# Kernel optimization log

Hardware: AMD Instinct MI355X
Metric: run time of the kernel (lower is better)

Reference implementation:

```python
"""One layer of a bidirectional hybrid encoder with parallel head groups (Hymba-style).

A single pre-RMSNorm mixer sub-layer per layer. One combined input projection feeds two head groups:
  * group A: grouped-query softmax attention, 8 query heads / 2 kv heads, head_dim 128, per-head
    RMS-normalised q/k (QK-norm), 2-D axial rotary positions over a GRID_W-wide token grid,
    bidirectional, evaluated in 128-query blocks; output multiplied by a SiLU gate path.
  * group B: bidirectional mLSTM matrix memory, 4 heads (qk dim 128, v dim 256), exponential input
    gate, sigmoid forget gate, running-max stabiliser, chunkwise-parallel form; one scan per
    direction with separate gate parameters, directions summed, sigmoid output gate, per-head
    RMS norm, then a SiLU gate path.
Group outputs are concatenated and passed through one output projection back to the residual.

Inputs:  x_prompt (BATCH, SEQ, D_MODEL), x_sample (DEC_BATCH, DEC_SEQ, D_MODEL), weights stacked over DEPTH.
Outputs: (y_prompt (BATCH, SEQ, D_MODEL), y_sample (DEC_BATCH, DEC_SEQ, D_MODEL)).
"""
import math
import jax, jax.numpy as jnp
from jax import lax

D_MODEL = 2048
BATCH = 8
SEQ = 2048
DEPTH = 1
DEC_BATCH = 16
DEC_SEQ = 2048

D_MIX = 2048
ATTN_HEADS = 8
ATTN_KV_HEADS = 2
ATTN_HEAD_DIM = 128
ATTN_WIDTH = ATTN_HEADS * ATTN_HEAD_DIM
KV_WIDTH = ATTN_KV_HEADS * ATTN_HEAD_DIM
MLSTM_HEADS = 4
MLSTM_QK_DIM = 128
MLSTM_V_DIM = 256
MLSTM_QK_WIDTH = MLSTM_HEADS * MLSTM_QK_DIM
MLSTM_WIDTH = MLSTM_HEADS * MLSTM_V_DIM
N_GATE_COLS = 4 * MLSTM_HEADS
GRID_W = 64
ROPE_THETA = 10000.0
Q_BLOCK = 128
CHUNK = 128
EPS = 1e-6
IN_SPLITS = (ATTN_WIDTH, KV_WIDTH, KV_WIDTH, ATTN_WIDTH,
             MLSTM_QK_WIDTH, MLSTM_QK_WIDTH, MLSTM_WIDTH, MLSTM_WIDTH, MLSTM_WIDTH,
             N_GATE_COLS)
D_IN_PROJ = ATTN_WIDTH + 2 * KV_WIDTH + ATTN_WIDTH + 2 * MLSTM_QK_WIDTH + 3 * MLSTM_WIDTH + N_GATE_COLS


def rmsnorm(x, g):
    xf = x.astype(jnp.float32)
    y = xf * lax.rsqrt(jnp.mean(xf * xf, axis=-1, keepdims=True) + EPS) * g.astype(jnp.float32)
    return y.astype(x.dtype)


def axial_rope_tables(S):
    rows = S // GRID_W
    row = jnp.repeat(jnp.arange(rows), GRID_W).astype(jnp.float32)
    col = jnp.tile(jnp.arange(GRID_W), rows).astype(jnp.float32)
    nf = ATTN_HEAD_DIM // 4
    inv = 1.0 / (ROPE_THETA ** (jnp.arange(nf, dtype=jnp.float32) / nf))
    ang_r = row[:, None] * inv
    ang_c = col[:, None] * inv
    ang = jnp.concatenate([ang_r, ang_r, ang_c, ang_c], axis=-1)
    return jnp.cos(ang), jnp.sin(ang)


def apply_axial_rope(x, cos, sin):
    q = ATTN_HEAD_DIM // 4
    x1, x2, x3, x4 = x[..., :q], x[..., q:2 * q], x[..., 2 * q:3 * q], x[..., 3 * q:]
    rot = jnp.concatenate([-x2, x1, -x4, x3], axis=-1)
    return x * cos[None, :, None, :] + rot * sin[None, :, None, :]


def blocked_gqa_attention(q, k, v):
    B, S, H, D = q.shape
    G = H // ATTN_KV_HEADS
    nblk = S // Q_BLOCK
    scale = 1.0 / math.sqrt(D)
    qb = q.reshape(B, nblk, Q_BLOCK, ATTN_KV_HEADS, G, D).transpose(1, 0, 2, 3, 4, 5)

    def one_block(qi):
        s = jnp.einsum('bqkgd,bskd->bkgqs', qi, k) * scale
        p = jax.nn.softmax(s, axis=-1)
        return jnp.einsum('bkgqs,bskd->bqkgd', p, v)

    o = lax.map(one_block, qb)
    return o.transpose(1, 0, 2, 3, 4, 5).reshape(B, S, H * D)


def mlstm_chunkwise(q, k, v, i_pre, logf):
    B, H, S, dk = q.shape
    dv = v.shape[-1]
    nc = S // CHUNK

    def to_chunks(a):
        return jnp.moveaxis(a.reshape(a.shape[:2] + (nc, CHUNK) + a.shape[3:]), 2, 0)

    qc, kc, vc, ic, fc = (to_chunks(a) for a in (q, k, v, i_pre, logf))
    mask = jnp.tril(jnp.ones((CHUNK, CHUNK), dtype=bool))

    def step(carry, inp):
        C, n, m = carry
        qq, kk, vv, ii, ff = inp
        b = jnp.cumsum(ff, axis=-1)
        g = b[..., -1]
        a = b[..., :, None] - b[..., None, :] + ii[..., None, :]
        a = jnp.where(mask, a, -jnp.inf)
        inter = b + m[..., None]
        m_t = jnp.maximum(inter, jnp.max(a, axis=-1))
        w = jnp.exp(a - m_t[..., None])
        si = jnp.exp(inter - m_t)
        qk = jnp.einsum('bhtd,bhsd->bhts', qq, kk) * w
        num = jnp.einsum('bhts,bhsv->bhtv', qk, vv) + si[..., None] * jnp.einsum('bhtd,bhdv->bhtv', qq, C)
        den = jnp.sum(qk, axis=-1) + si * jnp.einsum('bhtd,bhd->bht', qq, n)
        h = num / jnp.maximum(jnp.abs(den), jnp.exp(-m_t))[..., None]
        e = g[..., None] - b + ii
        m_new = jnp.maximum(g + m, jnp.max(e, axis=-1))
        sc = jnp.exp(g + m - m_new)
        we = jnp.exp(e - m_new[..., None])
        C_new = sc[..., None, None] * C + jnp.einsum('bhs,bhsd,bhsv->bhdv', we, kk, vv)
        n_new = sc[..., None] * n + jnp.einsum('bhs,bhsd->bhd', we, kk)
        return (C_new, n_new, m_new), h

    init = (jnp.zeros((B, H, dk, dv), jnp.float32), jnp.zeros((B, H, dk), jnp.float32),
            jnp.zeros((B, H), jnp.float32))
    _, hs = lax.scan(step, init, (qc, kc, vc, ic, fc))
    return jnp.moveaxis(hs, 0, 2).reshape(B, H, S, dv)


def hybrid_layer(x, norm_g, w_in, b_gates, q_norm_g, k_norm_g, mlstm_norm_g, w_out):
    B, S, _ = x.shape
    f32 = jnp.float32
    h = rmsnorm(x, norm_g)
    proj = h @ w_in
    parts = []
    off = 0
    for size in IN_SPLITS:
        parts.append(proj[..., off:off + size])
        off += size
    aq, ak, av, az, mq, mk, mv, mo, mz, gates = parts

    cos, sin = axial_rope_tables(S)
    aq = rmsnorm(aq.reshape(B, S, ATTN_HEADS, ATTN_HEAD_DIM), q_norm_g).astype(f32)
    ak = rmsnorm(ak.reshape(B, S, ATTN_KV_HEADS, ATTN_HEAD_DIM), k_norm_g).astype(f32)
    av = av.reshape(B, S, ATTN_KV_HEADS, ATTN_HEAD_DIM).astype(f32)
    aq = apply_axial_rope(aq, cos, sin)
    ak = apply_axial_rope(ak, cos, sin)
    attn_out = blocked_gqa_attention(aq, ak, av).astype(x.dtype) * jax.nn.silu(az)

    g4 = (gates.astype(f32) + b_gates.astype(f32)).reshape(B, S, 4, MLSTM_HEADS)
    g4 = jnp.transpose(g4, (2, 0, 3, 1))
    i_f, f_f, i_b, f_b = g4[0], g4[1], g4[2], g4[3]
    mq = mq.astype(f32).reshape(B, S, MLSTM_HEADS, MLSTM_QK_DIM).transpose(0, 2, 1, 3) * (MLSTM_QK_DIM ** -0.5)
    mk = mk.astype(f32).reshape(B, S, MLSTM_HEADS, MLSTM_QK_DIM).transpose(0, 2, 1, 3)
    mv = mv.astype(f32).reshape(B, S, MLSTM_HEADS, MLSTM_V_DIM).transpose(0, 2, 1, 3)
    h_fwd = mlstm_chunkwise(mq, mk, mv, i_f, jax.nn.log_sigmoid(f_f))
    fl = lambda a: jnp.flip(a, axis=2)
    h_bwd = fl(mlstm_chunkwise(fl(mq), fl(mk), fl(mv), fl(i_b), fl(jax.nn.log_sigmoid(f_b))))
    hm = (h_fwd + h_bwd).transpose(0, 2, 1, 3)
    hm = jax.nn.sigmoid(mo.astype(f32)).reshape(B, S, MLSTM_HEADS, MLSTM_V_DIM) * hm
    hm = rmsnorm(hm, mlstm_norm_g.reshape(MLSTM_HEADS, MLSTM_V_DIM))
    mlstm_out = hm.reshape(B, S, MLSTM_WIDTH).astype(x.dtype) * jax.nn.silu(mz)

    y = jnp.concatenate([attn_out, mlstm_out], axis=-1) @ w_out
    return x + y.astype(x.dtype)


def trunk(x, norm_g, w_in, b_gates, q_norm_g, k_norm_g, mlstm_norm_g, w_out):
    for l in range(DEPTH):
        x = hybrid_layer(x, norm_g[l], w_in[l], b_gates[l], q_norm_g[l], k_norm_g[l],
                         mlstm_norm_g[l], w_out[l])
    return x


def setup_inputs(seed: int = 0) -> dict:
    key = jax.random.key(seed)
    ks = jax.random.split(key, 9)
    x_prompt = jax.random.normal(ks[0], (BATCH, SEQ, D_MODEL), jnp.float32)
    x_sample = jax.random.normal(ks[1], (DEC_BATCH, DEC_SEQ, D_MODEL), jnp.float32)
    norm_g = 1.0 + 0.02 * jax.random.normal(ks[2], (DEPTH, D_MODEL), jnp.float32)
    w_in = jax.random.normal(ks[3], (DEPTH, D_MODEL, D_IN_PROJ), jnp.float32) * (D_MODEL ** -0.5)
    fb = jnp.linspace(3.0, 6.0, MLSTM_HEADS, dtype=jnp.float32)
    zb = jnp.zeros((MLSTM_HEADS,), jnp.float32)
    gate_base = jnp.concatenate([zb, fb, zb, fb])
    b_gates = gate_base[None, :] + 0.1 * jax.random.normal(ks[4], (DEPTH, N_GATE_COLS), jnp.float32)
    q_norm_g = 1.0 + 0.02 * jax.random.normal(ks[5], (DEPTH, ATTN_HEAD_DIM), jnp.float32)
    k_norm_g = 1.0 + 0.02 * jax.random.normal(ks[6], (DEPTH, ATTN_HEAD_DIM), jnp.float32)
    mlstm_norm_g = 1.0 + 0.02 * jax.random.normal(ks[7], (DEPTH, MLSTM_WIDTH), jnp.float32)
    w_out = jax.random.normal(ks[8], (DEPTH, D_MIX, D_MODEL), jnp.float32) * (D_MIX ** -0.5)
    return {"x_prompt": x_prompt, "x_sample": x_sample, "norm_g": norm_g, "w_in": w_in,
            "b_gates": b_gates, "q_norm_g": q_norm_g, "k_norm_g": k_norm_g,
            "mlstm_norm_g": mlstm_norm_g, "w_out": w_out}


def reference(x_prompt, x_sample, norm_g, w_in, b_gates, q_norm_g, k_norm_g, mlstm_norm_g, w_out):
    y_prompt = trunk(x_prompt, norm_g, w_in, b_gates, q_norm_g, k_norm_g, mlstm_norm_g, w_out)
    y_sample = trunk(x_sample, norm_g, w_in, b_gates, q_norm_g, k_norm_g, mlstm_norm_g, w_out)
    return (y_prompt, y_sample)
```

## Files before the change

kernel.hip:

```cpp
#include <hip/hip_runtime.h>
#include <hip/hip_bf16.h>
#include <hip/hip_cooperative_groups.h>
#include <cstdio>
#include <cstdint>
#include <cmath>
namespace cg = cooperative_groups;

#ifndef HY_SEPARATE_ROPE
#define HY_SEPARATE_ROPE 0
#endif
#ifndef HY_SCHED_J
#define HY_SCHED_J 1
#endif
#ifndef HY_MLSTM_REF
#define HY_MLSTM_REF 0
#endif
#ifndef HY_N_LAUNCHES
#define HY_N_LAUNCHES 1
#endif

constexpr int SEQ = 2048, NSEQ = 24, NTOK = NSEQ * SEQ, TOK_PROMPT = 8 * SEQ, DM = 2048;
constexpr int NPROJ = 6672, NP256 = 6656;
constexpr float EPS = 1e-6f;

constexpr size_t MiB = 1u << 20;
constexpr size_t WS_CTL = 0, CTL_ZERO_BYTES = 1 * MiB;
constexpr int CW_BAR = 4096, CW_QUEUE = 8192;
constexpr size_t WS_ROPE = 1 * MiB;
constexpr size_t WS_W8T = 2 * MiB;
constexpr size_t WS_W1B = 14 * MiB;
constexpr size_t WS_WGT = 18 * MiB;
constexpr size_t WS_SW = 19 * MiB;
constexpr size_t WS_SA = 20 * MiB;
constexpr size_t WS_W2T = 30 * MiB;
constexpr size_t WS_GATES = 38 * MiB;
constexpr size_t WS_H = 42 * MiB;
constexpr size_t WS_HF = WS_H, WS_HB = WS_H + 96 * MiB;
constexpr size_t WS_MIX = 234 * MiB;
constexpr size_t DO_H8 = 0, DO_Q = 96 * MiB;
constexpr float QK8_SCALE = 16.f;
constexpr float A8_SCALE = 256.f, W8_SCALE = 512.f;
constexpr size_t WS_AK = 426 * MiB, WS_AV = 450 * MiB;
constexpr size_t WS_AZ = 474 * MiB;
constexpr size_t WS_MQ = 570 * MiB, WS_MK = 618 * MiB;
constexpr size_t WS_MV = 666 * MiB, WS_MO = 762 * MiB, WS_MZ = 858 * MiB;
constexpr size_t WS_END = 954 * MiB;

typedef unsigned short bf16;
__device__ __forceinline__ unsigned f2bf(float f) { unsigned u = __builtin_bit_cast(unsigned, f); return (u + 0x7fffu + ((u >> 16) & 1u)) >> 16; }
__device__ __forceinline__ unsigned pk2(float lo, float hi) { return f2bf(lo) | (f2bf(hi) << 16); }
__device__ __forceinline__ float bf2f(unsigned short b) { return __builtin_bit_cast(float, (unsigned)b << 16); }
__device__ __forceinline__ float bflo(unsigned w) { return __builtin_bit_cast(float, w << 16); }
__device__ __forceinline__ float bfhi(unsigned w) { return __builtin_bit_cast(float, w & 0xffff0000u); }
constexpr int NQA = 2560, NB0 = 2560, NB1 = 3584, NQ8 = 5632;
__device__ __forceinline__ unsigned pk4f8(float a, float b, float c, float d) {
    a = __builtin_fminf(__builtin_fmaxf(a, -448.f), 448.f); b = __builtin_fminf(__builtin_fmaxf(b, -448.f), 448.f); c = __builtin_fminf(__builtin_fmaxf(c, -448.f), 448.f); d = __builtin_fminf(__builtin_fmaxf(d, -448.f), 448.f);
    int w = 0; w = __builtin_amdgcn_cvt_pk_fp8_f32(a, b, w, false); w = __builtin_amdgcn_cvt_pk_fp8_f32(c, d, w, true); return (unsigned)w; }
__device__ __forceinline__ float log_sigmoid_f(float x) { return x >= 0.f ? -log1pf(expf(-x)) : x - log1pf(expf(x)); }
namespace pg8 {
#define PG8_LAS __attribute__((address_space(3)))
typedef unsigned short bf16_t;
typedef short bf16x8 __attribute__((ext_vector_type(8)));
typedef float f32x4 __attribute__((ext_vector_type(4)));
typedef unsigned u32x4 __attribute__((ext_vector_type(4)));
typedef int i32x4 __attribute__((ext_vector_type(4)));
constexpr int F8_TILES = 8;
constexpr int BM = 256, BK = 64, HALF = 128, HTB = HALF * BK * 2  , STAGE_BYTES = 8 * HTB, NXCD = 8, WGM = 8;

__host__ __device__ __forceinline__ int lds_byte(int r, int c) { const int st = (r >> 4) * 2 + (c >> 5), rr = r & 15, cc = c & 31, ob = rr * 64 + cc * 2; return st * 1024 + (ob ^ (((ob >> 9) & 1) << 5)); }
__host__ __device__ __forceinline__ void stage_rc(int b, int& R, int& C) { const int st = b / 1024, sb = b % 1024, swz = sb ^ (((sb >> 9) & 1) << 5); R = (st >> 1) * 16 + swz / 64; C = (st & 1) * 32 + (swz % 64) / 2; }
__host__ __device__ __forceinline__ int perm32(int rho) { const int n = rho >> 4, i = rho & 15; return 8 * (i >> 2) + 4 * n + (i & 3); }

// ... 51 lines not shown
#pragma unroll
                    for (int bj = 0; bj < 2; ++bj) { const f32x4 a = val(ai, bj, m, 0), b = val(ai, bj, m, 1);
                        float s = ((a[0] * a[0] + a[1] * a[1]) + (a[2] * a[2] + a[3] * a[3])) + ((b[0] * b[0] + b[1] * b[1]) + (b[2] * b[2] + b[3] * b[3]));
                        s += __shfl_xor(s, 16); s += __shfl_xor(s, 32);
                        if (fq == 0) xch[((ai * HALF + wr * 64 + m * 16 + fr) * 2 + bj) * 4 + wc] = s; }
            asm volatile("s_waitcnt lgkmcnt(0)" ::: "memory"); __builtin_amdgcn_s_barrier(); asm volatile("" ::: "memory");
            unsigned char* base = pn < 4 ? qb : ws + WS_AK; const int ldc = (pn < 4) ? 1024 : 256; const int colt = (pn < 4) ? pn * 256 : 0;
            PG8_LAS float* R = ropeL; const int j0 = 16 * (wc & 1) + 4 * fq;
#pragma unroll
            for (int ai = 0; ai < 2; ++ai)
#pragma unroll
                for (int m = 0; m < 4; ++m) { const int row = row0 + ai * HALF + m * 16; const int tl = row & (SEQ - 1); const int pos = (wc < 2) ? (tl >> 6) : (tl & 63);
                    const f32x4 cs0 = *(const PG8_LAS f32x4*)(R + (pos * 32 + j0) * 2), cs1 = *(const PG8_LAS f32x4*)(R + (pos * 32 + j0) * 2 + 4);
#pragma unroll
                    for (int bj = 0; bj < 2; ++bj) { const f32x4 pt = *(const PG8_LAS f32x4*)(xch + ((ai * HALF + wr * 64 + m * 16 + fr) * 2 + bj) * 4);
                        const float rstd = 1.f / sqrtf(((pt[0] + pt[1]) + (pt[2] + pt[3])) * (1.f / 128.f) + EPS);
                        const f32x4 y1 = val(ai, bj, m, 0) * rstd * g1, y2 = val(ai, bj, m, 1) * rstd * g2;
                        const float o10 = y1[0] * cs0[0] - y2[0] * cs0[1], o11 = y1[1] * cs0[2] - y2[1] * cs0[3], o12 = y1[2] * cs1[0] - y2[2] * cs1[1], o13 = y1[3] * cs1[2] - y2[3] * cs1[3];
                        const float o20 = y2[0] * cs0[0] + y1[0] * cs0[1], o21 = y2[1] * cs0[2] + y1[1] * cs0[3], o22 = y2[2] * cs1[0] + y1[2] * cs1[1], o23 = y2[3] * cs1[2] + y1[3] * cs1[3];
                        unsigned char* dst = base + (size_t)row * ldc + colt + bj * HALF + cb;
                        *(unsigned*)dst = pk4f8(o10 * QK8_SCALE, o11 * QK8_SCALE, o12 * QK8_SCALE, o13 * QK8_SCALE); *(unsigned*)(dst + 32) = pk4f8(o20 * QK8_SCALE, o21 * QK8_SCALE, o22 * QK8_SCALE, o23 * QK8_SCALE); } }
            return;
        }
        size_t off; int ldc, colt;
        if (pn < 4)       { off = 0; ldc = 1024; colt = pn * 256; }
        else if (pn == 4) { off = WS_AK;  ldc = 256;  colt = 0; }
        else if (pn == 5) { off = WS_AV;  ldc = 256;  colt = 0; }
        else if (pn < 10) { off = WS_AZ;  ldc = 1024; colt = (pn - 6) * 256; }
        else if (pn < 12) { off = WS_MQ;  ldc = 512;  colt = (pn - 10) * 256; }
        else if (pn < 14) { off = WS_MK;  ldc = 512;  colt = (pn - 12) * 256; }
        else if (pn < 18) { off = WS_MV;  ldc = 1024; colt = (pn - 14) * 256; }
        else if (pn < 22) { off = WS_MO;  ldc = 1024; colt = (pn - 18) * 256; }
        else              { off = WS_MZ;  ldc = 1024; colt = (pn - 22) * 256; }
        bf16_t* base = (bf16_t*)(pn < 4 ? qb : ws + off);
        const int col0 = colt + wc * 32 + 8 * fq;
#pragma unroll
        for (int ai = 0; ai < 2; ++ai)
#pragma unroll
            for (int m = 0; m < 4; ++m) { bf16_t* rowp = base + (size_t)(row0 + ai * HALF + m * 16) * ldc + col0;
#pragma unroll
                for (int bj = 0; bj < 2; ++bj) { const f32x4 v0 = val(ai, bj, m, 0), v1 = val(ai, bj, m, 1);
                    u32x4 w; w.x = cvt_pk_bf16(v0[0], v0[1]); w.y = cvt_pk_bf16(v0[2], v0[3]); w.z = cvt_pk_bf16(v1[0], v1[1]); w.w = cvt_pk_bf16(v1[2], v1[3]);
                    *(u32x4*)(rowp + bj * HALF) = w; } }
    }
};
struct EpiNull { static constexpr bool PERM = true, AFTER_DRAIN = false, PREFETCH = false; static constexpr int NSTORE = 0;
    __device__ __forceinline__ void operator()(const f32x4 (&acc)[2][2][4][2], const Unit& u, int wr, int wc, int fr, int fq) const {
#pragma unroll
        for (int ai = 0; ai < 2; ++ai)
#pragma unroll
            for (int bj = 0; bj < 2; ++bj)
#pragma unroll
                for (int m = 0; m < 4; ++m) asm volatile("" :: "v"(acc[ai][bj][m][0]), "v"(acc[ai][bj][m][1])); } };
struct EpiOut {
    static constexpr bool PERM = false, AFTER_DRAIN = false, PREFETCH = false; static constexpr int NSTORE = 32;
    const float* xp; const float* xs; float* out;
    __device__ __forceinline__ void operator()(const f32x4 (&acc)[2][2][4][2], const Unit& u, int wr, int wc, int fr, int fq) const {
        const int row0 = u.pm * BM + wr * 64 + fr; const int col0 = u.pn * BM + wc * 32 + 4 * fq;
        const bool pr = row0 < TOK_PROMPT; const float* xb = (pr ? xp : xs) + col0;
        const size_t xsub = pr ? 0 : (size_t)TOK_PROMPT * DM; float* ob = out + col0;
        f32x4 xr[4][4];
#define EPO_LOAD(g_) do { const size_t ro_ = (size_t)(row0 + ((g_) >> 2) * HALF + ((g_) & 3) * 16) * DM - xsub; \
            xr[(g_) & 3][0] = *(const f32x4*)(xb + ro_); xr[(g_) & 3][1] = *(const f32x4*)(xb + ro_ + 16); xr[(g_) & 3][2] = *(const f32x4*)(xb + ro_ + HALF); xr[(g_) & 3][3] = *(const f32x4*)(xb + ro_ + HALF + 16); } while (0)
        EPO_LOAD(0); EPO_LOAD(1); EPO_LOAD(2);
#pragma unroll
        for (int g = 0; g < 8; ++g) { if (g + 3 < 8) EPO_LOAD(g + 3);
// ... 116 lines not shown
#pragma unroll
                for (int m = 0; m < 4; ++m)
#pragma unroll
                    for (int n = 0; n < 2; ++n) { acc[a][b][m][n] = (f32x4){0.f, 0.f, 0.f, 0.f}; if constexpr (MODE != 0) asm volatile("" : "+v"(acc[a][b][m][n])); }
        cur = nxt; cA = nA; cB = nB; ++ui;
        if constexpr (ALIGN_EPI) { if (wr == 1) PG8_BAR; }
    }
    PG8_WAIT_V(0);
    if constexpr (!ALIGN_EPI) { if (wr == 0) PG8_BAR; }
    PG8_BAR;
    if constexpr (Epi::AFTER_DRAIN) { E.fused(acc, cur, wr, wc, fr, fq, lds, wid, lane); S.done(cur); }
#undef PG8_SA
#undef PG8_SB
#undef PG8_STAGE
#undef PG8_LDA
#undef PG8_LDB
#undef PG8_MMA
#undef PG8_MMAW_F8
#undef PG8_MMAW_BF
#undef PG8_MMA_F8
#undef PG8_MMA_I8
#undef PG8_MMA_BF
#undef PG8_CAT8
#undef PG8_WAIT_V
#undef PG8_WAIT_L
#undef PG8_BAR
#undef PG8_SCHED
}
}
namespace attn {
using bf16 = __hip_bfloat16;
constexpr int   D = 128, NW = 8, QBLK = 32, KVBLK = 64;
constexpr float SCALE = 0.088388347648318440f / (QK8_SCALE * QK8_SCALE);
constexpr float THR = 8.f;
constexpr int SDEPTH = 2;
constexpr int LDQ = 1024, LDK = 256, LDO = 4096, LDZ = 1024;
constexpr size_t SHM_V = KVBLK * D * 2, SHM_K = KVBLK * D, SHM_ATTN = 65536 + NW * 64 * 4;
using bf16x8 = __attribute__((ext_vector_type(8))) short;
using s16x4  = __attribute__((ext_vector_type(4))) short;
using f32x16 = __attribute__((ext_vector_type(16))) float;
using f32x8  = __attribute__((ext_vector_type(8))) float;
using u32x4  = __attribute__((ext_vector_type(4))) unsigned;
#define KSWZ(row, colB) ((row) * 128 + ((colB) ^ ((((row) >> 1) & 7) << 4)))
typedef int i32x8 __attribute__((ext_vector_type(8)));
typedef int i32x4a __attribute__((ext_vector_type(4)));
#define SBAR() __builtin_amdgcn_sched_barrier(0)
__device__ __forceinline__ int crow(int r, int hi) { return (r & 3) + 8 * (r >> 2) + 4 * hi; }
__device__ __forceinline__ unsigned cvtpk(float lo, float hi) {
  unsigned r; asm volatile("v_cvt_pk_bf16_f32 %0, %1, %2" : "=v"(r) : "v"(lo), "v"(hi)); return r;
}
template <typename TIn> struct Stage;
template <> struct Stage<bf16>  { using T = bf16x8;
  __device__ static __forceinline__ T ld8(const bf16* p) { return *reinterpret_cast<const bf16x8*>(p); }
  __device__ static __forceinline__ bf16x8 tobf(T x) { return x; } };
template <> struct Stage<float> { using T = f32x8;
  __device__ static __forceinline__ T ld8(const float* p) { return *reinterpret_cast<const f32x8*>(p); }
  __device__ static __forceinline__ bf16x8 tobf(T x) {
    u32x4 w = {cvtpk(x[0], x[1]), cvtpk(x[2], x[3]), cvtpk(x[4], x[5]), cvtpk(x[6], x[7])}; return *reinterpret_cast<bf16x8*>(&w); } };

__device__ __forceinline__ void partialSM(f32x16& p0, f32x16& p1, float& m_reg, float& mn, float& alpha) {
  constexpr float C = SCALE * 1.4426950408889634f;
  float pmax = p0[0]; for (int r = 1; r < 16; ++r) pmax = fmaxf(pmax, p0[r]); for (int r = 0; r < 16; ++r) pmax = fmaxf(pmax, p1[r]);
  { auto rr = __builtin_amdgcn_permlane32_swap(__float_as_uint(pmax), __float_as_uint(pmax), false, false);
    pmax = fmaxf(__uint_as_float(rr[0]), __uint_as_float(rr[1])); }
  if (__builtin_expect(__all(pmax - m_reg <= THR / SCALE), 1)) { mn = m_reg; alpha = 1.f; }
  else { mn = fmaxf(m_reg, pmax); alpha = __builtin_amdgcn_exp2f((m_reg - mn) * C); m_reg = mn; }
  float mnC = -mn * C;
  for (int r = 0; r < 16; ++r) p0[r] = fmaf(p0[r], C, mnC); for (int r = 0; r < 16; ++r) p1[r] = fmaf(p1[r], C, mnC);
  for (int r = 0; r < 16; ++r) p0[r] = __builtin_amdgcn_exp2f(p0[r]);
}
__device__ __forceinline__ void finishSM(f32x16& p0, f32x16& p1, float alpha, float& l_reg, bf16x8& pa0, bf16x8& pa1, bf16x8& pa2, bf16x8& pa3) {
  for (int r = 0; r < 16; ++r) p1[r] = __builtin_amdgcn_exp2f(p1[r]);
  float ps = 0; for (int r = 0; r < 16; ++r) ps += p0[r]; for (int r = 0; r < 16; ++r) ps += p1[r];
  { auto rr = __builtin_amdgcn_permlane32_swap(__float_as_uint(ps), __float_as_uint(ps), false, false);
    ps = __uint_as_float(rr[0]) + __uint_as_float(rr[1]); }
  l_reg = l_reg * alpha + ps;
#define PK4(P, BASE, OUT) do { unsigned a0 = cvtpk(P[BASE + 0], P[BASE + 1]), a1 = cvtpk(P[BASE + 2], P[BASE + 3]);   \
    unsigned b0 = cvtpk(P[BASE + 4], P[BASE + 5]), b1 = cvtpk(P[BASE + 6], P[BASE + 7]);                              \
    auto r0 = __builtin_amdgcn_permlane32_swap(a0, b0, false, false); auto r1 = __builtin_amdgcn_permlane32_swap(a1, b1, false, false); \
    u32x4 w = {r0[0], r1[0], r0[1], r1[1]}; OUT = *reinterpret_cast<bf16x8*>(&w); } while (0)
  PK4(p0, 0, pa0); PK4(p0, 8, pa1); PK4(p1, 0, pa2); PK4(p1, 8, pa3);
#undef PK4
}
__device__ __forceinline__ void qkt(f32x16& p0, f32x16& p1, const unsigned char* Ks, const i32x8* qf, int r32, int hi) {
  i32x8 ka[2], kb[2];
#pragma unroll
  for (int s = 0; s < 2; ++s) { const int cb = 64 * s + 32 * hi;
    const i32x4a a0 = *reinterpret_cast<const i32x4a*>(Ks + KSWZ(r32, cb)), a1 = *reinterpret_cast<const i32x4a*>(Ks + KSWZ(r32, cb + 16));
    const i32x4a b0 = *reinterpret_cast<const i32x4a*>(Ks + KSWZ(32 + r32, cb)), b1 = *reinterpret_cast<const i32x4a*>(Ks + KSWZ(32 + r32, cb + 16));
    ka[s] = __builtin_shufflevector(a0, a1, 0, 1, 2, 3, 4, 5, 6, 7); kb[s] = __builtin_shufflevector(b0, b1, 0, 1, 2, 3, 4, 5, 6, 7); }
  asm volatile("v_mfma_f32_32x32x64_f8f6f4 %0, %1, %2, 0" : "=&v"(p0) : "v"(ka[0]), "v"(qf[0]));
  asm volatile("v_mfma_f32_32x32x64_f8f6f4 %0, %1, %2, 0" : "=&v"(p1) : "v"(kb[0]), "v"(qf[0]));
  asm volatile("v_mfma_f32_32x32x64_f8f6f4 %0, %1, %2, %0" : "+v"(p0) : "v"(ka[1]), "v"(qf[1]));
  asm volatile("v_mfma_f32_32x32x64_f8f6f4 %0, %1, %2, %0\n\ts_nop 15\n\ts_nop 7" : "+v"(p1) : "v"(kb[1]), "v"(qf[1]));
}
__device__ __forceinline__ int v_st(int k, int c) { const int kk = (k & ~0xC) | ((k & 4) << 1) | ((k & 8) >> 1); return ((kk >> 3) * 4 + (c >> 5)) * 512 + ((kk & 7) * 32 + (c & 31)) * 2; }
__device__ __forceinline__ int v_rd_base(int lane) { return ((lane & 3) << 3) | (((lane >> 2) & 3) << 6) | (((lane >> 4) & 1) << 5) | (((lane >> 5) & 1) << 8); }
constexpr int v_rd_off(int d0, int ks, int half) { return d0 * 512 + ks * 4096 + half * 2048; }
template <int OFF> __device__ __forceinline__ s16x4 tr_read(int vb) {
  s16x4 r; asm volatile("ds_read_b64_tr_b16 %0, %1 offset:%2" : "=&v"(r) : "v"(vb), "i"(OFF) : "memory"); return r;
}
template <int D0> __device__ __forceinline__ void pv_one(f32x16& od, int vb, bf16x8 pa0, bf16x8 pa1, bf16x8 pa2, bf16x8 pa3) {
  const s16x4 l0 = tr_read<v_rd_off(D0, 0, 0)>(vb), h0 = tr_read<v_rd_off(D0, 0, 1)>(vb), l1 = tr_read<v_rd_off(D0, 1, 0)>(vb), h1 = tr_read<v_rd_off(D0, 1, 1)>(vb);
  const s16x4 l2 = tr_read<v_rd_off(D0, 2, 0)>(vb), h2 = tr_read<v_rd_off(D0, 2, 1)>(vb), l3 = tr_read<v_rd_off(D0, 3, 0)>(vb), h3 = tr_read<v_rd_off(D0, 3, 1)>(vb);
  asm volatile("s_waitcnt lgkmcnt(0)" ::: "memory"); SBAR();
#define PK(L, H) (bf16x8){L[0], L[1], L[2], L[3], H[0], H[1], H[2], H[3]}
  od = __builtin_amdgcn_mfma_f32_32x32x16_bf16(pa0, PK(l0, h0), od, 0, 0, 0);
  od = __builtin_amdgcn_mfma_f32_32x32x16_bf16(pa1, PK(l1, h1), od, 0, 0, 0);
  od = __builtin_amdgcn_mfma_f32_32x32x16_bf16(pa2, PK(l2, h2), od, 0, 0, 0);
  od = __builtin_amdgcn_mfma_f32_32x32x16_bf16(pa3, PK(l3, h3), od, 0, 0, 0);
#undef PK
}
__device__ __forceinline__ void pv_d0(f32x16* o, int vb, bf16x8 pa0, bf16x8 pa1, bf16x8 pa2, bf16x8 pa3) {
  pv_one<0>(o[0], vb, pa0, pa1, pa2, pa3); pv_one<1>(o[1], vb, pa0, pa1, pa2, pa3); pv_one<2>(o[2], vb, pa0, pa1, pa2, pa3); pv_one<3>(o[3], vb, pa0, pa1, pa2, pa3);
}

template <typename TQ>
__device__ __forceinline__ void attn_dense_body(const unsigned char* __restrict__ Qb, const unsigned char* __restrict__ Kh, const bf16* __restrict__ Vh,
                                                unsigned char* Ob, const unsigned short* __restrict__ Zb, int seq, char* lds) {
  using St = Stage<bf16>; using SQ = Stage<TQ>;
  int tid = threadIdx.x; asm volatile("" : "+v"(tid));
  const int wid = tid >> 6, lane = tid & 63, r32 = lane & 31, hi = lane >> 5;
  bf16* V_lds = (bf16*)lds; unsigned char* K_lds = (unsigned char*)(lds + 2 * SHM_V);
  float* ws = (float*)(lds + 65536) + wid * 64; float* li_l = ws; float* al_l = ws + 32;
  float m_reg = -1e30f, l_reg = 0; f32x16 o[4] = {}; i32x8 qr[2];
  const unsigned char* Qw = Qb + (long)(wid * QBLK + r32) * LDQ + hi * 32;
#pragma unroll
  for (int s2 = 0; s2 < 2; ++s2) { const i32x4a lo = *reinterpret_cast<const i32x4a*>(Qw + 64 * s2), hi4 = *reinterpret_cast<const i32x4a*>(Qw + 64 * s2 + 16); qr[s2] = __builtin_shufflevector(lo, hi4, 0, 1, 2, 3, 4, 5, 6, 7); }
  const int sr = tid >> 4, sc = (tid & 15) * 8, vst0 = v_st(sr, sc), vst1 = v_st(32 + sr, sc);
  const int kr = tid >> 3, kc = (tid & 7) * 16, kst = KSWZ(kr, kc);
  const int vb0 = (int)(uintptr_t)V_lds + v_rd_base(lane);
  struct { typename St::T vs0, vs1; i32x4a ks; } sr_[SDEPTH];
#define SLOAD(i, k0) do { sr_[i].vs0 = St::ld8(&Vh[(long)((k0) + sr) * LDK + sc]); sr_[i].vs1 = St::ld8(&Vh[(long)((k0) + 32 + sr) * LDK + sc]); \
    sr_[i].ks = *reinterpret_cast<const i32x4a*>(Kh + (long)((k0) + kr) * LDK + kc); } while (0)
#define SWRITE(b, i) do { *(bf16x8*)((char*)V_lds + (b) * SHM_V + vst0) = St::tobf(sr_[i].vs0);          \
    *(bf16x8*)((char*)V_lds + (b) * SHM_V + vst1) = St::tobf(sr_[i].vs1);                                \
    *(i32x4a*)(K_lds + (b) * SHM_K + kst) = sr_[i].ks; } while (0)
#define SWAIT() do { if constexpr (SDEPTH == 2) asm volatile("s_waitcnt vmcnt(3)" ::: "memory"); else asm volatile("s_waitcnt vmcnt(0)" ::: "memory"); } while (0)
#define RESC(a) do { if (__any((a) < 1.f)) { if (hi == 0) al_l[r32] = (a); asm volatile("s_waitcnt lgkmcnt(0)" ::: "memory"); \
    for (int d = 0; d < 4; ++d) for (int r = 0; r < 16; ++r) o[d][r] *= al_l[crow(r, hi)]; } } while (0)
  f32x16 pA0, pA1, pB0, pB1; float mnA, mnB, alA, alB; bf16x8 pa0, pa1, pa2, pa3; const int NT = seq / KVBLK;
  constexpr int SE = 0, SO = SDEPTH - 1;
  SLOAD(SE, 0); asm volatile("s_waitcnt vmcnt(0)" ::: "memory"); SWRITE(0, SE); __syncthreads();
  qkt(pA0, pA1, K_lds, qr, r32, hi); partialSM(pA0, pA1, m_reg, mnA, alA);
  SLOAD(SO, KVBLK); if constexpr (SDEPTH == 2) { if (2 < NT) SLOAD(SE, 2 * KVBLK); }
  SWAIT(); SWRITE(1, SO); __syncthreads();
  for (int j = 1; j + 1 < NT; j += 2) {
    SBAR(); qkt(pB0, pB1, K_lds + SHM_K, qr, r32, hi);
    finishSM(pA0, pA1, alA, l_reg, pa0, pa1, pa2, pa3); SBAR();
    SLOAD(SO, (j + SDEPTH) * KVBLK); SBAR();
    pv_d0(o, vb0, pa0, pa1, pa2, pa3); partialSM(pB0, pB1, m_reg, mnB, alB);
    __syncthreads(); SWAIT(); SWRITE(0, SE);
    RESC(alB); __syncthreads();
    SBAR(); qkt(pA0, pA1, K_lds, qr, r32, hi);
    finishSM(pB0, pB1, alB, l_reg, pa0, pa1, pa2, pa3); SBAR();
    if (SDEPTH == 1 || j + 3 < NT) SLOAD(SE, (j + 1 + SDEPTH) * KVBLK); SBAR();
    pv_d0(o, vb0 + (int)SHM_V, pa0, pa1, pa2, pa3); partialSM(pA0, pA1, m_reg, mnA, alA);
    __syncthreads(); SWAIT(); SWRITE(1, SO);
    RESC(alA); __syncthreads();
  }
  SBAR(); qkt(pB0, pB1, K_lds + SHM_K, qr, r32, hi);
  finishSM(pA0, pA1, alA, l_reg, pa0, pa1, pa2, pa3); SBAR();
  pv_d0(o, vb0, pa0, pa1, pa2, pa3); partialSM(pB0, pB1, m_reg, mnB, alB);
  __syncthreads(); RESC(alB);
  finishSM(pB0, pB1, alB, l_reg, pa0, pa1, pa2, pa3); SBAR();
  pv_d0(o, vb0 + (int)SHM_V, pa0, pa1, pa2, pa3);
  if (hi == 0) li_l[r32] = l_reg; asm volatile("s_waitcnt lgkmcnt(0)" ::: "memory");
  float rli[16];
#pragma unroll
  for (int r = 0; r < 16; ++r) rli[r] = __builtin_amdgcn_rcpf(li_l[crow(r, hi)]);
  __syncthreads();
  { unsigned short* stg = (unsigned short*)(lds + wid * 8192);
#pragma unroll
    for (int r = 0; r < 16; ++r) { const int orow = crow(r, hi);
#pragma unroll
      for (int d0 = 0; d0 < 4; ++d0) { unsigned u = __builtin_bit_cast(unsigned, o[d0][r] * rli[r]); u = (u + 0x7fffu + ((u >> 16) & 1u)) >> 16; stg[orow * 128 + d0 * 32 + r32] = (unsigned short)u; } }
    asm volatile("s_waitcnt lgkmcnt(0)" ::: "memory");
    unsigned char* Ow = Ob + (long)(wid * QBLK) * LDO; const unsigned short* Zw = Zb + (long)(wid * QBLK) * LDZ;
#pragma unroll 2
    for (int i = 0; i < 8; ++i) { const int row = i * 4 + (lane >> 4), ch = lane & 15;
      const u32x4 ov = *(const u32x4*)(stg + row * 128 + ch * 8); const u32x4 zv = *(const u32x4*)(Zw + (long)row * LDZ + ch * 8); float g8[8];
#pragma unroll
      for (int e = 0; e < 4; ++e) { const float z0 = __builtin_bit_cast(float, zv[e] << 16), z1 = __builtin_bit_cast(float, zv[e] & 0xffff0000u);
        g8[2 * e] = __builtin_bit_cast(float, ov[e] << 16) * (z0 * __builtin_amdgcn_rcpf(1.f + __expf(-z0))) * A8_SCALE; g8[2 * e + 1] = __builtin_bit_cast(float, ov[e] & 0xffff0000u) * (z1 * __builtin_amdgcn_rcpf(1.f + __expf(-z1))) * A8_SCALE; }
      typedef unsigned u32x2o __attribute__((ext_vector_type(2)));
      u32x2o w; w.x = pk4f8(g8[0], g8[1], g8[2], g8[3]); w.y = pk4f8(g8[4], g8[5], g8[6], g8[7]);
      *(u32x2o*)(Ow + (long)row * LDO + ch * 8) = w; } }
#undef SLOAD
#undef SWRITE
#undef SWAIT
#undef RESC
}

}
namespace ml {
typedef short bf16x8 __attribute__((ext_vector_type(8)));
typedef short v4i16 __attribute__((ext_vector_type(4)));
typedef float f32x4 __attribute__((ext_vector_type(4)));
typedef float f32x16 __attribute__((ext_vector_type(16)));
typedef unsigned u32x4 __attribute__((ext_vector_type(4)));
typedef unsigned u32x2 __attribute__((ext_vector_type(2)));
#define ML_LAS __attribute__((address_space(3)))
constexpr int BUFB = 65536, Q_OFF = 0, K_OFF = 16384, V_OFF = 32768;
// ... 632 lines not shown
#ifndef HY_ML_PROBE_MODE
#define HY_ML_PROBE_MODE 0
#endif
#define DUP(k) (((HY_DUP_MASK) >> (k)) & 1)
#define GRID_BAR_CG() do { cg::this_grid().sync(); } while (0)
#define GRID_BAR() do { if (!xposted) { xbar = xcd_barrier_post(ctl + CW_BAR, bst); xposted = true; } xcd_barrier(xbar); } while (0)

    if (IN(0) && DUP(0)) { p0_prologue(args, lds, vcu, G, tid, wave, lane); __syncthreads(); }
    if (IN(0)) { p0_prologue(args, lds, vcu, G, tid, wave, lane); if (BOTH(0)) GRID_BAR(); }

    if (IN(1)) {
        { const float* Rg = (const float*)(ws + WS_ROPE); LAS float* Rl = (LAS float*)(lds + ROPE_LDS_OFF); LAS float* Gl = (LAS float*)(lds + QKG_LDS_OFF);
          for (int e = tid; e < 64 * 32 * 2; e += NWAVES * 64) Rl[e] = Rg[e];
          if (tid < 128) { Gl[tid] = args.in[5][tid]; Gl[128 + tid] = args.in[6][tid]; }
          __syncthreads(); }
        { pg8::Gemm g{(const pg8::bf16_t*)((unsigned char*)args.out + DO_H8), (const pg8::bf16_t*)(ws + WS_W8T), NTOK, NQ8, DM / 2, DM / 128}; pg8::StaticOrder S; S.init(NTOK, NQ8, G, bx);
          pg8::EpiProjT<0, 2> E{ws, (PG8_LAS float*)(lds + XCH_OFF), (PG8_LAS float*)(lds + ROPE_LDS_OFF), (PG8_LAS float*)(lds + QKG_LDS_OFF), (unsigned char*)args.out + DO_Q, (PG8_LAS float*)(lds + SCL_LDS_OFF), (const float*)(ws + WS_SA), (const float*)(ws + WS_SW)};
          pg8::gemm_phase<pg8::EpiProjT<0, 2>, pg8::StaticOrder, true, true, 2>(lds, g, S, E); }
        { pg8::Gemm g{(const pg8::bf16_t*)(ws + WS_H), (const pg8::bf16_t*)(ws + WS_W1B), NTOK, NB1 - NB0, DM, DM / 64}; pg8::StaticOrder S; S.init(NTOK, NB1 - NB0, G, bx);
          pg8::EpiProjT<NB0 / 256, 0> E{ws, (PG8_LAS float*)(lds + XCH_OFF), (PG8_LAS float*)(lds + ROPE_LDS_OFF), (PG8_LAS float*)(lds + QKG_LDS_OFF), (unsigned char*)args.out + DO_Q, nullptr, nullptr, nullptr};
          pg8::gemm_phase<pg8::EpiProjT<NB0 / 256, 0>, pg8::StaticOrder, true, true, 0>(lds, g, S, E); }
        { const int nun = (NTOK / 256) * (NQ8 / 256), full = nun / G, rem = nun - full * G, light = G - rem;
          if (bx >= rem) for (int it = (bx - rem) * NWAVES + wave; it < NTOK / 48; it += light * NWAVES) gate_rows48(ws, args.in[4], it * 48, lane); }
        if (BOTH(1)) GRID_BAR();
    }

static_assert(!HY_SEPARATE_ROPE, "the attention body takes fp8 q / k rows, which only the fused in-projection epilogue writes");
#if HY_SEPARATE_ROPE
    if (IN(2)) { p2_qknorm_rope(args, vcu, G, wave, lane); if (BOTH(2)) GRID_BAR(); }
#endif

#define ATTN_UNIT(grp_, w_) do { const int b_ = (grp_) >> 1, kvh_ = (grp_) & 1, h_ = kvh_ * 4 + ((w_) >> 3), qb_ = (w_) & 7; const size_t row0_ = (size_t)b_ * SEQ + qb_ * 256; \
        const unsigned char* Q_ = (const unsigned char*)args.out + DO_Q + row0_ * 1024 + h_ * 128; unsigned char* O_ = ws + WS_MIX + row0_ * 4096 + h_ * 128; const unsigned char* K_ = ws + WS_AK + (size_t)b_ * SEQ * 256 + kvh_ * 128; \
        const attn::bf16* V_ = (const attn::bf16*)(ws + WS_AV) + (size_t)b_ * SEQ * 256 + kvh_ * 128; const bf16* Z_ = (const bf16*)(ws + WS_AZ) + row0_ * 1024 + h_ * 128; \
        int seqv_ = SEQ; asm volatile("" : "+s"(seqv_)); attn::attn_dense_body<attn::bf16>(Q_, K_, V_, O_, Z_, seqv_, (char*)lds_raw); __syncthreads(); } while (0)
#if HY_SCHED_J
    const bool schedJ = one_launch && G == 256;
    if (schedJ) {
        const int xl = vcu >> 5, s = vcu & 31;
        if (s < 24) ml::mlstm_item<0>(ws, lds, xl * 24 + s, tid);
        else for (int j = 0; j < 2; ++j) ATTN_UNIT(xl, 2 * (s - 24) + j);
        GRID_BAR();
        const int n_rest = (s < 16) ? 6 : 5, n_p5 = (s < 16) ? 8 : 16, p5_0 = (s < 16) ? 8 * (xl * 16 + s) : 1024 + 16 * (xl * 16 + (s - 16));
        int p5_done = 0;
        for (int jr = 0; jr < n_rest; ++jr) {
            if ((jr & 1) == 0) { const int tgt = (n_p5 * ((jr >> 1) + 1)) / 3;
                p5_batch(args, lds, p5_0 + p5_done, tgt - p5_done); p5_done = tgt; }
            const int li = s + 32 * jr;
            const int grp = (li < 16) ? xl : xl + 8 * (1 + ((li - 16) >> 5)), w = (li < 16) ? 16 + li : (li - 16) & 31;
            ATTN_UNIT(grp, w);
        }
        GRID_BAR();
    }
#else
    const bool schedJ = false;
#endif

    if (!schedJ && IN(3)) {
        for (int u = vcu; u < NSEQ * 2 * 32; u += G) ATTN_UNIT(u >> 5, u & 31);
        if (BOTH(3)) GRID_BAR();
    }

    if (!schedJ && IN(4) && DUP(4)) {
#if HY_MLSTM_REF
        p4_mlstm_recurrent(args, lds, vcu, G, tid);
#else
        for (int item = vcu; item < NSEQ * 8; item += G) ml::mlstm_item<HY_ML_PROBE_MODE>(ws, lds, item, tid);
// ... 56 lines not shown
```

Before: 1.880 ms.

## Quantize V and softmax probabilities to fp8 for PV MFMA in attention

The in-projection epilogue now writes V as fp8 in a transposed per-(batch, kv-head) layout, built with DPP lane shuffles and byte permutes. The attention body loads this fp8 V into a swizzled LDS tile and packs P as fp8, so the PV product runs as one 32x32x64 fp8 MFMA per d-block instead of four bf16 MFMAs with transpose reads. This halves V traffic and LDS use and cuts MFMA count, with the extra scale folded into the final normaliser. The rescale threshold also drops from 8 to 3, so rescales happen more often and P stays in fp8 range. The cost is lower precision in P and V, plus extra nops for MFMA hazards.

```diff
diff --git a/kernel.hip b/kernel.hip
--- a/kernel.hip
+++ b/kernel.hip
@@ -38,6 +38,7 @@
 constexpr size_t WS_HF = WS_H, WS_HB = WS_H + 96 * MiB;
 constexpr size_t WS_MIX = 234 * MiB;
 constexpr size_t DO_H8 = 0, DO_Q = 96 * MiB;
+constexpr float V8_SCALE = 16.f, P8_SCALE = 16.f;
 constexpr float QK8_SCALE = 16.f;
 constexpr float A8_SCALE = 256.f, W8_SCALE = 512.f;
 constexpr size_t WS_AK = 426 * MiB, WS_AV = 450 * MiB;
@@ -155,6 +156,24 @@
         else if (pn < 18) { off = WS_MV;  ldc = 1024; colt = (pn - 14) * 256; }
         else if (pn < 22) { off = WS_MO;  ldc = 1024; colt = (pn - 18) * 256; }
         else              { off = WS_MZ;  ldc = 1024; colt = (pn - 22) * 256; }
+        if constexpr (MODE == 2) { if (pn == 5) {
+            unsigned char* VT = ws + WS_AV;
+            int fr_ = fr, fq_ = fq; asm volatile("" : "+v"(fr_), "+v"(fq_));
+            const int b = u.pm >> 3, tile0 = (u.pm & 7) * 4 + wr, qi = fr_ & 3; const unsigned sel = (unsigned)qi | ((unsigned)(4 + qi) << 8);
+#pragma unroll
+            for (int ai = 0; ai < 2; ++ai)
+#pragma unroll
+                for (int m = 0; m < 4; ++m)
+#pragma unroll
+                    for (int bj = 0; bj < 2; ++bj)
+#pragma unroll
+                        for (int n = 0; n < 2; ++n) { const f32x4 v = val(ai, bj, m, n) * V8_SCALE; const int w = (int)pk4f8(v[0], v[1], v[2], v[3]);
+                            const unsigned w0 = (unsigned)__builtin_amdgcn_update_dpp(0, w, 0x00, 0xf, 0xf, false), w1 = (unsigned)__builtin_amdgcn_update_dpp(0, w, 0x55, 0xf, 0xf, false);
+                            const unsigned w2 = (unsigned)__builtin_amdgcn_update_dpp(0, w, 0xaa, 0xf, 0xf, false), w3 = (unsigned)__builtin_amdgcn_update_dpp(0, w, 0xff, 0xf, 0xf, false);
+                            const unsigned x01 = __builtin_amdgcn_perm(w1, w0, sel), x23 = __builtin_amdgcn_perm(w3, w2, sel), o4 = __builtin_amdgcn_perm(x23, x01, 0x05040100u);
+                            const int d = 32 * wc + 8 * fq_ + 4 * n + qi, dw = ((fr_ >> 2) & 1) * 8 + (m >> 1) * 4 + (m & 1) * 2 + ((fr_ >> 3) & 1);
+                            *(unsigned*)(VT + ((size_t)((b * 2 + bj) * 128 + d)) * 2048 + (tile0 + 2 * ai) * 64 + dw * 4) = o4; }
+            return; } }
         bf16_t* base = (bf16_t*)(pn < 4 ? qb : ws + off);
         const int col0 = colt + wc * 32 + 8 * fq;
 #pragma unroll
@@ -337,16 +356,17 @@
 using bf16 = __hip_bfloat16;
 constexpr int   D = 128, NW = 8, QBLK = 32, KVBLK = 64;
 constexpr float SCALE = 0.088388347648318440f / (QK8_SCALE * QK8_SCALE);
-constexpr float THR = 8.f;
+constexpr float THR = 3.f;
 constexpr int SDEPTH = 2;
 constexpr int LDQ = 1024, LDK = 256, LDO = 4096, LDZ = 1024;
-constexpr size_t SHM_V = KVBLK * D * 2, SHM_K = KVBLK * D, SHM_ATTN = 65536 + NW * 64 * 4;
+constexpr size_t SHM_V = KVBLK * D, SHM_K = KVBLK * D, SHM_ATTN = 65536 + NW * 64 * 4;
 using bf16x8 = __attribute__((ext_vector_type(8))) short;
 using s16x4  = __attribute__((ext_vector_type(4))) short;
 using f32x16 = __attribute__((ext_vector_type(16))) float;
 using f32x8  = __attribute__((ext_vector_type(8))) float;
 using u32x4  = __attribute__((ext_vector_type(4))) unsigned;
 #define KSWZ(row, colB) ((row) * 128 + ((colB) ^ ((((row) >> 1) & 7) << 4)))
+#define VSWZ(row, colB) ((row) * 64 + ((colB) ^ ((((row) >> 2) & 3) << 4)))
 typedef int i32x8 __attribute__((ext_vector_type(8)));
 typedef int i32x4a __attribute__((ext_vector_type(4)));
 #define SBAR() __builtin_amdgcn_sched_barrier(0)
@@ -374,18 +394,15 @@
   for (int r = 0; r < 16; ++r) p0[r] = fmaf(p0[r], C, mnC); for (int r = 0; r < 16; ++r) p1[r] = fmaf(p1[r], C, mnC);
   for (int r = 0; r < 16; ++r) p0[r] = __builtin_amdgcn_exp2f(p0[r]);
 }
-__device__ __forceinline__ void finishSM(f32x16& p0, f32x16& p1, float alpha, float& l_reg, bf16x8& pa0, bf16x8& pa1, bf16x8& pa2, bf16x8& pa3) {
+__device__ __forceinline__ void finishSM(f32x16& p0, f32x16& p1, float alpha, float& l_reg, i32x8& pa) {
   for (int r = 0; r < 16; ++r) p1[r] = __builtin_amdgcn_exp2f(p1[r]);
   float ps = 0; for (int r = 0; r < 16; ++r) ps += p0[r]; for (int r = 0; r < 16; ++r) ps += p1[r];
   { auto rr = __builtin_amdgcn_permlane32_swap(__float_as_uint(ps), __float_as_uint(ps), false, false);
     ps = __uint_as_float(rr[0]) + __uint_as_float(rr[1]); }
   l_reg = l_reg * alpha + ps;
-#define PK4(P, BASE, OUT) do { unsigned a0 = cvtpk(P[BASE + 0], P[BASE + 1]), a1 = cvtpk(P[BASE + 2], P[BASE + 3]);   \
-    unsigned b0 = cvtpk(P[BASE + 4], P[BASE + 5]), b1 = cvtpk(P[BASE + 6], P[BASE + 7]);                              \
-    auto r0 = __builtin_amdgcn_permlane32_swap(a0, b0, false, false); auto r1 = __builtin_amdgcn_permlane32_swap(a1, b1, false, false); \
-    u32x4 w = {r0[0], r1[0], r0[1], r1[1]}; OUT = *reinterpret_cast<bf16x8*>(&w); } while (0)
-  PK4(p0, 0, pa0); PK4(p0, 8, pa1); PK4(p1, 0, pa2); PK4(p1, 8, pa3);
-#undef PK4
+#pragma unroll
+  for (int q = 0; q < 4; ++q) { pa[q] = (int)pk4f8(p0[4 * q] * P8_SCALE, p0[4 * q + 1] * P8_SCALE, p0[4 * q + 2] * P8_SCALE, p0[4 * q + 3] * P8_SCALE);
+    pa[4 + q] = (int)pk4f8(p1[4 * q] * P8_SCALE, p1[4 * q + 1] * P8_SCALE, p1[4 * q + 2] * P8_SCALE, p1[4 * q + 3] * P8_SCALE); }
 }
 __device__ __forceinline__ void qkt(f32x16& p0, f32x16& p1, const unsigned char* Ks, const i32x8* qf, int r32, int hi) {
   i32x8 ka[2], kb[2];
@@ -399,52 +416,39 @@
   asm volatile("v_mfma_f32_32x32x64_f8f6f4 %0, %1, %2, %0" : "+v"(p0) : "v"(ka[1]), "v"(qf[1]));
   asm volatile("v_mfma_f32_32x32x64_f8f6f4 %0, %1, %2, %0\n\ts_nop 15\n\ts_nop 7" : "+v"(p1) : "v"(kb[1]), "v"(qf[1]));
 }
-__device__ __forceinline__ int v_st(int k, int c) { const int kk = (k & ~0xC) | ((k & 4) << 1) | ((k & 8) >> 1); return ((kk >> 3) * 4 + (c >> 5)) * 512 + ((kk & 7) * 32 + (c & 31)) * 2; }
-__device__ __forceinline__ int v_rd_base(int lane) { return ((lane & 3) << 3) | (((lane >> 2) & 3) << 6) | (((lane >> 4) & 1) << 5) | (((lane >> 5) & 1) << 8); }
-constexpr int v_rd_off(int d0, int ks, int half) { return d0 * 512 + ks * 4096 + half * 2048; }
-template <int OFF> __device__ __forceinline__ s16x4 tr_read(int vb) {
-  s16x4 r; asm volatile("ds_read_b64_tr_b16 %0, %1 offset:%2" : "=&v"(r) : "v"(vb), "i"(OFF) : "memory"); return r;
-}
-template <int D0> __device__ __forceinline__ void pv_one(f32x16& od, int vb, bf16x8 pa0, bf16x8 pa1, bf16x8 pa2, bf16x8 pa3) {
-  const s16x4 l0 = tr_read<v_rd_off(D0, 0, 0)>(vb), h0 = tr_read<v_rd_off(D0, 0, 1)>(vb), l1 = tr_read<v_rd_off(D0, 1, 0)>(vb), h1 = tr_read<v_rd_off(D0, 1, 1)>(vb);
-  const s16x4 l2 = tr_read<v_rd_off(D0, 2, 0)>(vb), h2 = tr_read<v_rd_off(D0, 2, 1)>(vb), l3 = tr_read<v_rd_off(D0, 3, 0)>(vb), h3 = tr_read<v_rd_off(D0, 3, 1)>(vb);
-  asm volatile("s_waitcnt lgkmcnt(0)" ::: "memory"); SBAR();
-#define PK(L, H) (bf16x8){L[0], L[1], L[2], L[3], H[0], H[1], H[2], H[3]}
-  od = __builtin_amdgcn_mfma_f32_32x32x16_bf16(pa0, PK(l0, h0), od, 0, 0, 0);
-  od = __builtin_amdgcn_mfma_f32_32x32x16_bf16(pa1, PK(l1, h1), od, 0, 0, 0);
-  od = __builtin_amdgcn_mfma_f32_32x32x16_bf16(pa2, PK(l2, h2), od, 0, 0, 0);
-  od = __builtin_amdgcn_mfma_f32_32x32x16_bf16(pa3, PK(l3, h3), od, 0, 0, 0);
-#undef PK
-}
-__device__ __forceinline__ void pv_d0(f32x16* o, int vb, bf16x8 pa0, bf16x8 pa1, bf16x8 pa2, bf16x8 pa3) {
-  pv_one<0>(o[0], vb, pa0, pa1, pa2, pa3); pv_one<1>(o[1], vb, pa0, pa1, pa2, pa3); pv_one<2>(o[2], vb, pa0, pa1, pa2, pa3); pv_one<3>(o[3], vb, pa0, pa1, pa2, pa3);
-}
+template <int D0> __device__ __forceinline__ void pv_one(f32x16& od, const unsigned char* Vs, i32x8 pa, int r32, int hi) {
+  const i32x4a lo = *reinterpret_cast<const i32x4a*>(Vs + VSWZ(32 * D0 + r32, 32 * hi)), hi4 = *reinterpret_cast<const i32x4a*>(Vs + VSWZ(32 * D0 + r32, 32 * hi + 16));
+  const i32x8 vb = __builtin_shufflevector(lo, hi4, 0, 1, 2, 3, 4, 5, 6, 7);
+  if (D0 == 0) asm volatile("s_nop 1\n\tv_mfma_f32_32x32x64_f8f6f4 %0, %1, %2, %0" : "+v"(od) : "v"(pa), "v"(vb));
+  else asm volatile("v_mfma_f32_32x32x64_f8f6f4 %0, %1, %2, %0" : "+v"(od) : "v"(pa), "v"(vb));
+}
+__device__ __forceinline__ void pv_d0(f32x16* o, const unsigned char* Vs, i32x8 pa, int r32, int hi) {
+  pv_one<0>(o[0], Vs, pa, r32, hi); pv_one<1>(o[1], Vs, pa, r32, hi); pv_one<2>(o[2], Vs, pa, r32, hi); pv_one<3>(o[3], Vs, pa, r32, hi);
+}
+#define O_SETTLE() do { asm volatile("s_nop 15\n\ts_nop 7" ::: "memory"); SBAR(); } while (0)
 
 template <typename TQ>
-__device__ __forceinline__ void attn_dense_body(const unsigned char* __restrict__ Qb, const unsigned char* __restrict__ Kh, const bf16* __restrict__ Vh,
+__device__ __forceinline__ void attn_dense_body(const unsigned char* __restrict__ Qb, const unsigned char* __restrict__ Kh, const unsigned char* __restrict__ Vh,
                                                 unsigned char* Ob, const unsigned short* __restrict__ Zb, int seq, char* lds) {
   using St = Stage<bf16>; using SQ = Stage<TQ>;
   int tid = threadIdx.x; asm volatile("" : "+v"(tid));
   const int wid = tid >> 6, lane = tid & 63, r32 = lane & 31, hi = lane >> 5;
-  bf16* V_lds = (bf16*)lds; unsigned char* K_lds = (unsigned char*)(lds + 2 * SHM_V);
+  unsigned char* V_lds = (unsigned char*)lds; unsigned char* K_lds = (unsigned char*)(lds + 2 * SHM_V);
   float* ws = (float*)(lds + 65536) + wid * 64; float* li_l = ws; float* al_l = ws + 32;
   float m_reg = -1e30f, l_reg = 0; f32x16 o[4] = {}; i32x8 qr[2];
   const unsigned char* Qw = Qb + (long)(wid * QBLK + r32) * LDQ + hi * 32;
 #pragma unroll
   for (int s2 = 0; s2 < 2; ++s2) { const i32x4a lo = *reinterpret_cast<const i32x4a*>(Qw + 64 * s2), hi4 = *reinterpret_cast<const i32x4a*>(Qw + 64 * s2 + 16); qr[s2] = __builtin_shufflevector(lo, hi4, 0, 1, 2, 3, 4, 5, 6, 7); }
-  const int sr = tid >> 4, sc = (tid & 15) * 8, vst0 = v_st(sr, sc), vst1 = v_st(32 + sr, sc);
   const int kr = tid >> 3, kc = (tid & 7) * 16, kst = KSWZ(kr, kc);
-  const int vb0 = (int)(uintptr_t)V_lds + v_rd_base(lane);
-  struct { typename St::T vs0, vs1; i32x4a ks; } sr_[SDEPTH];
-#define SLOAD(i, k0) do { sr_[i].vs0 = St::ld8(&Vh[(long)((k0) + sr) * LDK + sc]); sr_[i].vs1 = St::ld8(&Vh[(long)((k0) + 32 + sr) * LDK + sc]); \
+  const int vr = tid >> 2, vc = (tid & 3) * 16, vst = VSWZ(vr, vc);
+  struct { i32x4a vs, ks; } sr_[SDEPTH];
+#define SLOAD(i, k0) do { sr_[i].vs = *reinterpret_cast<const i32x4a*>(Vh + (long)vr * 2048 + (k0) + vc); \
     sr_[i].ks = *reinterpret_cast<const i32x4a*>(Kh + (long)((k0) + kr) * LDK + kc); } while (0)
-#define SWRITE(b, i) do { *(bf16x8*)((char*)V_lds + (b) * SHM_V + vst0) = St::tobf(sr_[i].vs0);          \
-    *(bf16x8*)((char*)V_lds + (b) * SHM_V + vst1) = St::tobf(sr_[i].vs1);                                \
-    *(i32x4a*)(K_lds + (b) * SHM_K + kst) = sr_[i].ks; } while (0)
-#define SWAIT() do { if constexpr (SDEPTH == 2) asm volatile("s_waitcnt vmcnt(3)" ::: "memory"); else asm volatile("s_waitcnt vmcnt(0)" ::: "memory"); } while (0)
-#define RESC(a) do { if (__any((a) < 1.f)) { if (hi == 0) al_l[r32] = (a); asm volatile("s_waitcnt lgkmcnt(0)" ::: "memory"); \
+#define SWRITE(b, i) do { *(i32x4a*)(V_lds + (b) * SHM_V + vst) = sr_[i].vs; *(i32x4a*)(K_lds + (b) * SHM_K + kst) = sr_[i].ks; } while (0)
+#define SWAIT() do { if constexpr (SDEPTH == 2) asm volatile("s_waitcnt vmcnt(2)" ::: "memory"); else asm volatile("s_waitcnt vmcnt(0)" ::: "memory"); } while (0)
+#define RESC(a) do { if (__any((a) < 1.f)) { if (hi == 0) al_l[r32] = (a); asm volatile("s_waitcnt lgkmcnt(0)" ::: "memory"); O_SETTLE(); \
     for (int d = 0; d < 4; ++d) for (int r = 0; r < 16; ++r) o[d][r] *= al_l[crow(r, hi)]; } } while (0)
-  f32x16 pA0, pA1, pB0, pB1; float mnA, mnB, alA, alB; bf16x8 pa0, pa1, pa2, pa3; const int NT = seq / KVBLK;
+  f32x16 pA0, pA1, pB0, pB1; float mnA, mnB, alA, alB; i32x8 pa; const int NT = seq / KVBLK;
   constexpr int SE = 0, SO = SDEPTH - 1;
   SLOAD(SE, 0); asm volatile("s_waitcnt vmcnt(0)" ::: "memory"); SWRITE(0, SE); __syncthreads();
   qkt(pA0, pA1, K_lds, qr, r32, hi); partialSM(pA0, pA1, m_reg, mnA, alA);
@@ -452,28 +456,28 @@
   SWAIT(); SWRITE(1, SO); __syncthreads();
   for (int j = 1; j + 1 < NT; j += 2) {
     SBAR(); qkt(pB0, pB1, K_lds + SHM_K, qr, r32, hi);
-    finishSM(pA0, pA1, alA, l_reg, pa0, pa1, pa2, pa3); SBAR();
+    finishSM(pA0, pA1, alA, l_reg, pa); SBAR();
     SLOAD(SO, (j + SDEPTH) * KVBLK); SBAR();
-    pv_d0(o, vb0, pa0, pa1, pa2, pa3); partialSM(pB0, pB1, m_reg, mnB, alB);
+    pv_d0(o, V_lds, pa, r32, hi); partialSM(pB0, pB1, m_reg, mnB, alB);
     __syncthreads(); SWAIT(); SWRITE(0, SE);
     RESC(alB); __syncthreads();
     SBAR(); qkt(pA0, pA1, K_lds, qr, r32, hi);
-    finishSM(pB0, pB1, alB, l_reg, pa0, pa1, pa2, pa3); SBAR();
+    finishSM(pB0, pB1, alB, l_reg, pa); SBAR();
     if (SDEPTH == 1 || j + 3 < NT) SLOAD(SE, (j + 1 + SDEPTH) * KVBLK); SBAR();
-    pv_d0(o, vb0 + (int)SHM_V, pa0, pa1, pa2, pa3); partialSM(pA0, pA1, m_reg, mnA, alA);
+    pv_d0(o, V_lds + SHM_V, pa, r32, hi); partialSM(pA0, pA1, m_reg, mnA, alA);
     __syncthreads(); SWAIT(); SWRITE(1, SO);
     RESC(alA); __syncthreads();
   }
   SBAR(); qkt(pB0, pB1, K_lds + SHM_K, qr, r32, hi);
-  finishSM(pA0, pA1, alA, l_reg, pa0, pa1, pa2, pa3); SBAR();
-  pv_d0(o, vb0, pa0, pa1, pa2, pa3); partialSM(pB0, pB1, m_reg, mnB, alB);
+  finishSM(pA0, pA1, alA, l_reg, pa); SBAR();
+  pv_d0(o, V_lds, pa, r32, hi); partialSM(pB0, pB1, m_reg, mnB, alB);
   __syncthreads(); RESC(alB);
-  finishSM(pB0, pB1, alB, l_reg, pa0, pa1, pa2, pa3); SBAR();
-  pv_d0(o, vb0 + (int)SHM_V, pa0, pa1, pa2, pa3);
-  if (hi == 0) li_l[r32] = l_reg; asm volatile("s_waitcnt lgkmcnt(0)" ::: "memory");
+  finishSM(pB0, pB1, alB, l_reg, pa); SBAR();
+  pv_d0(o, V_lds + SHM_V, pa, r32, hi);
+  if (hi == 0) li_l[r32] = l_reg; asm volatile("s_waitcnt lgkmcnt(0)" ::: "memory"); O_SETTLE();
   float rli[16];
 #pragma unroll
-  for (int r = 0; r < 16; ++r) rli[r] = __builtin_amdgcn_rcpf(li_l[crow(r, hi)]);
+  for (int r = 0; r < 16; ++r) rli[r] = __builtin_amdgcn_rcpf(li_l[crow(r, hi)]) * (1.f / (P8_SCALE * V8_SCALE));
   __syncthreads();
   { unsigned short* stg = (unsigned short*)(lds + wid * 8192);
 #pragma unroll
@@ -1172,7 +1176,7 @@
 
 #define ATTN_UNIT(grp_, w_) do { const int b_ = (grp_) >> 1, kvh_ = (grp_) & 1, h_ = kvh_ * 4 + ((w_) >> 3), qb_ = (w_) & 7; const size_t row0_ = (size_t)b_ * SEQ + qb_ * 256; \
         const unsigned char* Q_ = (const unsigned char*)args.out + DO_Q + row0_ * 1024 + h_ * 128; unsigned char* O_ = ws + WS_MIX + row0_ * 4096 + h_ * 128; const unsigned char* K_ = ws + WS_AK + (size_t)b_ * SEQ * 256 + kvh_ * 128; \
-        const attn::bf16* V_ = (const attn::bf16*)(ws + WS_AV) + (size_t)b_ * SEQ * 256 + kvh_ * 128; const bf16* Z_ = (const bf16*)(ws + WS_AZ) + row0_ * 1024 + h_ * 128; \
+        const unsigned char* V_ = ws + WS_AV + (size_t)(grp_) * 128 * 2048; const bf16* Z_ = (const bf16*)(ws + WS_AZ) + row0_ * 1024 + h_ * 128; \
         int seqv_ = SEQ; asm volatile("" : "+s"(seqv_)); attn::attn_dense_body<attn::bf16>(Q_, K_, V_, O_, Z_, seqv_, (char*)lds_raw); __syncthreads(); } while (0)
 #if HY_SCHED_J
     const bool schedJ = one_launch && G == 256;
```

Measured after the change: 1.862 ms. About the same (-0.9%).
